# Optimization experiments

Measured on AMD Instinct MI355X. Metric: run time of the kernel, lower is better.

Reference implementation:

```python
import jax, jax.numpy as jnp
from jax import lax
import numpy as np

D_MODEL = 2048
BATCH = 1
SEQ = 8192
DEPTH = 4
DEC_BATCH = 8
DEC_SEQ = 64
PAST_LEN = 1024

CHUNK = 64
Q_BLOCK = 128
N_MIXERS = 3
HEAD_DIM = 128
ATTN_HEADS = 12
ATTN_W = ATTN_HEADS * HEAD_DIM
N_MEM = 256
MEM_HEADS = 4
MEM_W = MEM_HEADS * HEAD_DIM
GLA_HEADS = 4
GLA_DK = 192
GLA_DV = 384
GLA_KW = GLA_HEADS * GLA_DK
GLA_VW = GLA_HEADS * GLA_DV
GLA_RANK = 16
GLA_GATE_TEMP = 16.0
D_FF = 4 * D_MODEL
RMS_EPS = 1e-6
FOX_COLS = (ATTN_W, ATTN_W, ATTN_W, ATTN_HEADS, MEM_W)
SB_COLS = (ATTN_W, ATTN_W, ATTN_W, MEM_W)
GLA_COLS = (GLA_KW, GLA_KW, GLA_VW, GLA_VW, GLA_RANK, MEM_W)
N_FOX = len(range(0, DEPTH, N_MIXERS))
N_SB = len(range(1, DEPTH, N_MIXERS))
N_GLA = len(range(2, DEPTH, N_MIXERS))


def rmsnorm(x, g):
    xf = x.astype(jnp.float32)
    y = xf * lax.rsqrt(jnp.mean(jnp.square(xf), axis=-1, keepdims=True) + RMS_EPS)
    return (y * g.astype(jnp.float32)).astype(x.dtype)


def split_cols(z, sizes):
    return jnp.split(z, [int(c) for c in np.cumsum(sizes)[:-1]], axis=-1)


def heads(a, n, d):
    return a.reshape(a.shape[0], a.shape[1], n, d)


def query_blocks(a, nb):
    return jnp.swapaxes(a.reshape(a.shape[0], nb, Q_BLOCK, *a.shape[2:]), 0, 1)


def unblock(a):
    return jnp.swapaxes(a, 0, 1).reshape(a.shape[1], -1, *a.shape[3:])


def fox_attend(q, k, v, fq, fk, q_pos, k_pos):
    s = jnp.einsum('bqhd,bkhd->bhqk', q, k, preferred_element_type=jnp.float32) * (HEAD_DIM ** -0.5)
    bias = jnp.swapaxes(fq, 1, 2)[:, :, :, None] - jnp.swapaxes(fk, 1, 2)[:, :, None, :]
    s = jnp.where(k_pos[None, :] <= q_pos[:, None], s + bias, -jnp.inf)
    p = jax.nn.softmax(s, axis=-1)
    return jnp.einsum('bhqk,bkhd->bqhd', p.astype(v.dtype), v)


def sb_attend(q, k, v, q_pos, k_pos):
    z = jnp.einsum('bqhd,bkhd->bhqk', q, k, preferred_element_type=jnp.float32) * (HEAD_DIM ** -0.5)
    mask = k_pos[None, :] < q_pos[:, None]
    sp = jnp.where(mask, jax.nn.softplus(z), 0.0)
    after = lax.cumsum(sp, axis=3, reverse=True) - sp
    a = jnp.where(mask, jnp.exp(jax.nn.log_sigmoid(z) - after), 0.0)
    return jnp.einsum('bhqk,bkhd->bqhd', a.astype(v.dtype), v)


def fox_mixer(h, w_in, b_f, past):
    B, T, _ = h.shape
    q, k, v, f_logit, q_mem = split_cols(h @ w_in, FOX_COLS)
    q, k, v = (heads(a, ATTN_HEADS, HEAD_DIM) for a in (q, k, v))
    logf = jax.nn.log_sigmoid((f_logit + b_f).astype(jnp.float32))
    if past is None:
        F = jnp.cumsum(logf, axis=1)
        pos = jnp.arange(T)
        nb = T // Q_BLOCK

        def block(args):
            qb, fb, pb = args
            return fox_attend(qb, k, v, fb, F, pb, pos)

        o = unblock(lax.map(block, (query_blocks(q, nb), query_blocks(F, nb), pos.reshape(nb, Q_BLOCK))))
    else:
        pk, pv, plogf = past
        P = pk.shape[1]
        F = jnp.cumsum(jnp.concatenate([plogf.astype(jnp.float32), logf], axis=1), axis=1)
        o = fox_attend(q, jnp.concatenate([pk, k], axis=1), jnp.concatenate([pv, v], axis=1),
                       F[:, P:], F, P + jnp.arange(T), jnp.arange(P + T))
    return o.reshape(B, T, ATTN_W), q_mem, (k, v, logf.astype(h.dtype))


def sb_mixer(h, w_in, past):
    B, T, _ = h.shape
    q, k, v, q_mem = split_cols(h @ w_in, SB_COLS)
    q, k, v = (heads(a, ATTN_HEADS, HEAD_DIM) for a in (q, k, v))
    if past is None:
        pos = jnp.arange(T)
        nb = T // Q_BLOCK

        def block(args):
            qb, pb = args
            return sb_attend(qb, k, v, pb, pos)

        o = unblock(lax.map(block, (query_blocks(q, nb), pos.reshape(nb, Q_BLOCK))))
    else:
        pk, pv = past
        P = pk.shape[1]
        o = sb_attend(q, jnp.concatenate([pk, k], axis=1), jnp.concatenate([pv, v], axis=1),
                      P + jnp.arange(T), jnp.arange(P + T))
    return o.reshape(B, T, ATTN_W), q_mem, (k, v)


def gla_recurrence(q, k, v, log_a, S0):
    B, T, H, dk = q.shape
    C = min(CHUNK, T)
    n = T // C
    causal = jnp.tril(jnp.ones((C, C), dtype=bool))[None, :, :, None, None]

    def chunks(a):
        return jnp.swapaxes(a.astype(jnp.float32).reshape(B, n, C, *a.shape[2:]), 0, 1)

    def step(S, xs):
        qc, kc, vc, gc = xs
        G = jnp.cumsum(gc, axis=1)
        o_inter = jnp.einsum('bthk,bhkv->bthv', qc * jnp.exp(G), S)
        decay = jnp.exp(jnp.where(causal, G[:, :, None] - G[:, None, :], -jnp.inf))
        A = jnp.einsum('bthk,bshk,btshk->bhts', qc, kc, decay)
        o_intra = jnp.einsum('bhts,bshv->bthv', A, vc)
        G_last = G[:, -1]
        S_new = jnp.exp(G_last)[..., None] * S + jnp.einsum(
            'bshk,bshv->bhkv', kc * jnp.exp(G_last[:, None] - G), vc)
        return S_new, o_inter + o_intra

    S, o = lax.scan(step, S0.astype(jnp.float32), (chunks(q), chunks(k), chunks(v), chunks(log_a)))
    return unblock(o), S.astype(S0.dtype)


def gla_mixer(h, w_in, w_gate2, b_gate, b_r, norm_g, S0):
    B, T, _ = h.shape
    q, k, v, r, g_low, q_mem = split_cols(h @ w_in, GLA_COLS)
    log_a = jax.nn.log_sigmoid((g_low @ w_gate2 + b_gate).astype(jnp.float32)) / GLA_GATE_TEMP
    o, S = gla_recurrence(heads(q, GLA_HEADS, GLA_DK) * (GLA_DK ** -0.5), heads(k, GLA_HEADS, GLA_DK),
                          heads(v, GLA_HEADS, GLA_DV), heads(log_a, GLA_HEADS, GLA_DK), S0)
    o = rmsnorm(o.astype(h.dtype), norm_g).reshape(B, T, GLA_VW) * jax.nn.silu(r + b_r)
    return o, q_mem, S


def memory_kv(mem, g, w_kv):
    B, M, _ = mem.shape
    mk, mv = jnp.split(rmsnorm(mem, g) @ w_kv, 2, axis=-1)
    return mk.reshape(B, M, MEM_HEADS, HEAD_DIM), mv.reshape(B, M, MEM_HEADS, HEAD_DIM)


def memory_attend(q_mem, mk, mv):
    B, T, _ = q_mem.shape
    q = heads(q_mem, MEM_HEADS, HEAD_DIM)
    s = jnp.einsum('bqhd,bmhd->bhqm', q, mk, preferred_element_type=jnp.float32) * (HEAD_DIM ** -0.5)
    p = jax.nn.softmax(s, axis=-1)
    return jnp.einsum('bhqm,bmhd->bqhd', p.astype(mv.dtype), mv).reshape(B, T, MEM_W)


def squared_relu_mlp(h, w_up, w_down):
    return jnp.square(jax.nn.relu(h @ w_up)) @ w_down


def setup_inputs(seed: int = 0) -> dict:
    key = jax.random.key(seed)
    ks = jax.random.split(key, 32)
    D = D_MODEL

    def nrm(i, shape, scale):
        return jax.random.normal(ks[i], shape, jnp.float32) * scale

    return {
        'x_prompt': nrm(0, (BATCH, SEQ, D), 1.0),
        'x_sample': nrm(1, (DEC_BATCH, DEC_SEQ, D), 1.0),
        'cache_fox_k': nrm(2, (N_FOX, DEC_BATCH, PAST_LEN, ATTN_HEADS, HEAD_DIM), 1.0),
        'cache_fox_v': nrm(3, (N_FOX, DEC_BATCH, PAST_LEN, ATTN_HEADS, HEAD_DIM), 1.0),
        'cache_fox_logf': jax.nn.log_sigmoid(2.0 + nrm(4, (N_FOX, DEC_BATCH, PAST_LEN, ATTN_HEADS), 1.0)),
        'cache_sb_k': nrm(5, (N_SB, DEC_BATCH, PAST_LEN, ATTN_HEADS, HEAD_DIM), 1.0),
        'cache_sb_v': nrm(6, (N_SB, DEC_BATCH, PAST_LEN, ATTN_HEADS, HEAD_DIM), 1.0),
        'state_gla': nrm(7, (N_GLA, DEC_BATCH, GLA_HEADS, GLA_DK, GLA_DV), 0.5),
        'cache_mem_k': nrm(8, (DEPTH, DEC_BATCH, N_MEM, MEM_HEADS, HEAD_DIM), 1.0),
        'cache_mem_v': nrm(9, (DEPTH, DEC_BATCH, N_MEM, MEM_HEADS, HEAD_DIM), 1.0),
        'mem_prompt': nrm(10, (BATCH, N_MEM, D), 1.0),
        'norm_mix_g': 1.0 + nrm(11, (DEPTH, D), 0.02),
        'norm_mlp_g': 1.0 + nrm(12, (DEPTH, D), 0.02),
        'norm_mem_g': 1.0 + nrm(13, (DEPTH, D), 0.02),
        'norm_final_g': 1.0 + nrm(14, (D,), 0.02),
        'w_mem_kv': nrm(15, (DEPTH, D, 2 * MEM_W), D ** -0.5),
        'w_in_fox': nrm(16, (N_FOX, D, sum(FOX_COLS)), D ** -0.5),
        'b_forget': jax.random.uniform(ks[17], (N_FOX, ATTN_HEADS), jnp.float32, 0.0, 4.0),
        'w_out_fox': nrm(18, (N_FOX, ATTN_W + MEM_W, D), (ATTN_W + MEM_W) ** -0.5),
        'w_in_sb': nrm(19, (N_SB, D, sum(SB_COLS)), D ** -0.5),
        'w_out_sb': nrm(20, (N_SB, ATTN_W + MEM_W, D), (ATTN_W + MEM_W) ** -0.5),
        'w_in_gla': nrm(21, (N_GLA, D, sum(GLA_COLS)), D ** -0.5),
        'w_gate2_gla': nrm(22, (N_GLA, GLA_RANK, GLA_KW), GLA_RANK ** -0.5),
        'b_gate_gla': nrm(23, (N_GLA, GLA_KW), 0.1),
        'b_outgate_gla': nrm(24, (N_GLA, GLA_VW), 0.02),
        'norm_gla_g': 1.0 + nrm(25, (N_GLA, GLA_HEADS, GLA_DV), 0.02),
        'w_out_gla': nrm(26, (N_GLA, GLA_VW + MEM_W, D), (GLA_VW + MEM_W) ** -0.5),
        'w_up': nrm(27, (DEPTH, D, D_FF), D ** -0.5),
        'w_down': nrm(28, (DEPTH, D_FF, D), D_FF ** -0.5),
    }


def reference(x_prompt, x_sample, cache_fox_k, cache_fox_v, cache_fox_logf, cache_sb_k, cache_sb_v,
              state_gla, cache_mem_k, cache_mem_v, mem_prompt, norm_mix_g, norm_mlp_g, norm_mem_g,
              norm_final_g, w_mem_kv, w_in_fox, b_forget, w_out_fox, w_in_sb, w_out_sb, w_in_gla,
              w_gate2_gla, b_gate_gla, b_outgate_gla, norm_gla_g, w_out_gla, w_up, w_down):

    def trunk(x, sample):
        fox_st, sb_st, gla_st, mem_st = [], [], [], []
        for i in range(DEPTH):
            kind, j = i % N_MIXERS, i // N_MIXERS
            h = rmsnorm(x, norm_mix_g[i])
            if sample:
                mk, mv = cache_mem_k[i], cache_mem_v[i]
            else:
                mk, mv = memory_kv(mem_prompt, norm_mem_g[i], w_mem_kv[i])
                mem_st.append((mk, mv))
            if kind == 0:
                past = (cache_fox_k[j], cache_fox_v[j], cache_fox_logf[j]) if sample else None
                o, q_mem, st = fox_mixer(h, w_in_fox[j], b_forget[j], past)
                fox_st.append(st)
                w_out = w_out_fox[j]
            elif kind == 1:
                past = (cache_sb_k[j], cache_sb_v[j]) if sample else None
                o, q_mem, st = sb_mixer(h, w_in_sb[j], past)
                sb_st.append(st)
                w_out = w_out_sb[j]
            else:
                S0 = state_gla[j] if sample else jnp.zeros((x.shape[0], GLA_HEADS, GLA_DK, GLA_DV), x.dtype)
                o, q_mem, st = gla_mixer(h, w_in_gla[j], w_gate2_gla[j], b_gate_gla[j], b_outgate_gla[j],
                                         norm_gla_g[j], S0)
                gla_st.append(st)
                w_out = w_out_gla[j]
            x = x + jnp.concatenate([o, memory_attend(q_mem, mk, mv)], axis=-1) @ w_out
            x = x + squared_relu_mlp(rmsnorm(x, norm_mlp_g[i]), w_up[i], w_down[i])
        return rmsnorm(x, norm_final_g), fox_st, sb_st, gla_st, mem_st

    y_prompt, fox_p, sb_p, gla_p, mem_p = trunk(x_prompt, False)
    y_sample, fox_s, sb_s, gla_s, _ = trunk(x_sample, True)

    def stack(sts, n):
        return jnp.stack([st[n] for st in sts])

    return (y_prompt, y_sample,
            stack(fox_p, 0), stack(fox_p, 1), stack(fox_p, 2),
            stack(sb_p, 0), stack(sb_p, 1), jnp.stack(gla_p),
            stack(mem_p, 0), stack(mem_p, 1),
            stack(fox_s, 0), stack(fox_s, 1), stack(fox_s, 2),
            stack(sb_s, 0), stack(sb_s, 1), jnp.stack(gla_s))
```

## Files before the change

kernel.hip:

```cpp
#include <hip/hip_runtime.h>
#include <hip/hip_bf16.h>
#include <cstdio>
#include <cstdint>

#define MK_PER_PHASE 0
#ifndef MK_PER_PHASE
#define MK_PER_PHASE 0
#endif

constexpr int DM = 2048, TP = 8192, TS = 512, MT = TP + TS, NB = 8, CSEQ = 64, PAST = 1024, SKS = PAST + CSEQ;
constexpr int HD = 128, NH = 12, AW = NH * HD, MEMW = 512, NMEM = 256, MH = 4;
constexpr int GH = 4, GDK = 192, GDV = 384, GKW = GH * GDK, GVW = GH * GDV, GRANK = 16;
constexpr int DFF = 8192, ZLD = 5376, NLAYER = 4;
constexpr int NCHUNK = TP / 64 + NB;
constexpr float RMS_EPS = 1e-6f;

constexpr size_t O_YP = 0;
constexpr size_t O_YS = O_YP + (size_t)TP * DM;
constexpr size_t O_FKP = O_YS + (size_t)TS * DM;
constexpr size_t O_FVP = O_FKP + (size_t)2 * TP * AW;
constexpr size_t O_FLP = O_FVP + (size_t)2 * TP * AW;
constexpr size_t O_SKP = O_FLP + (size_t)2 * TP * NH;
constexpr size_t O_SVP = O_SKP + (size_t)TP * AW;
constexpr size_t O_GSP = O_SVP + (size_t)TP * AW;
// ... 20 lines not shown
constexpr size_t WS_OC = WS_Z + (size_t)MT * ZLD * 2;
constexpr size_t WS_U = WS_OC + (size_t)MT * DM * 2;
constexpr size_t WS_GU = WS_U + (size_t)MT * DFF * 2;
constexpr size_t WS_GDEC = WS_GU + (size_t)NCHUNK * GH * GDV * GDK * 4;
constexpr size_t WS_KVF = al256(WS_GDEC + (size_t)NCHUNK * GH * GDK * 4);
constexpr size_t KVS_ONE = (size_t)NB * SKS * AW * 2;
constexpr size_t WS_KVS = WS_KVF + 4 * KVS_ONE;
constexpr size_t WS_MEMC = WS_KVS + 2 * KVS_ONE;
constexpr size_t MEMC_ONE = (size_t)NB * NMEM * MEMW * 2;
constexpr size_t WS_MEMH = WS_MEMC + 8 * MEMC_ONE;
constexpr size_t WS_MKVB = WS_MEMH + (size_t)NLAYER * NMEM * DM * 2;
constexpr size_t WS_RSS = WS_MKVB + (size_t)NLAYER * NMEM * 1024 * 2;
constexpr size_t WS_END = WS_RSS + (size_t)2 * MT * 32 * 4;

constexpr int CW_BAR = 4096;

constexpr int LDS_WORK = 136 * 1024;
constexpr int MISC_OFF = LDS_WORK;
constexpr int LDS_BYTES = 147456;

#define GAS __attribute__((address_space(1)))
#define LAS __attribute__((address_space(3)))
typedef unsigned short bf16_t;
typedef unsigned u32x4 __attribute__((ext_vector_type(4)));
typedef unsigned u32x2 __attribute__((ext_vector_type(2)));
typedef float f32x4 __attribute__((ext_vector_type(4)));
typedef float f32x2 __attribute__((ext_vector_type(2)));
typedef float f32x16 __attribute__((ext_vector_type(16)));
typedef short bf16x8 __attribute__((ext_vector_type(8)));
typedef short s16x4 __attribute__((ext_vector_type(4)));
// ... 96 lines not shown
};

__device__ __forceinline__ void row_rstd8(const float* rss, int row0, int fq, float (&rs)[2][4]) {
    f32x4 a[2][4], b[2][4];
#pragma unroll
    for (int ai = 0; ai < 2; ++ai)
#pragma unroll
        for (int m = 0; m < 4; ++m) { const f32x4* p = (const f32x4*)(rss + (size_t)(row0 + ai * HALF + m * 16) * 32 + fq * 8); a[ai][m] = p[0]; b[ai][m] = p[1]; }
#pragma unroll
    for (int ai = 0; ai < 2; ++ai)
#pragma unroll
        for (int m = 0; m < 4; ++m) { const f32x4 v = a[ai][m] + b[ai][m]; float s = (v[0] + v[1]) + (v[2] + v[3]); s += __shfl_xor(s, 16); s += __shfl_xor(s, 32); rs[ai][m] = rsqrtf(s * (1.0f / DM) + RMS_EPS); }
}
struct EpiIn {
    static constexpr bool PERM = true, AFTER_DRAIN = false;
    bf16_t* z; const float* rss; float* out; bf16_t* kvb; bf16_t* mkvb; const float* bfg; int kind, j;
    __device__ __forceinline__ void operator()(const f32x4 (&acc)[2][2][4][2], const Unit& u, int wr, int wc, int fr, int fq) const {
        const int row0 = u.pm * BM + wr * 64 + fr, colt = u.pn * BM, col0 = colt + wc * 32 + 8 * fq;
        if (u.g != 0) {
            const int e = u.g - 1; const bool isv = colt >= MEMW; float* of = out + (isv ? O_MVP : O_MKP) + (size_t)e * NMEM * MEMW; bf16_t* ob = mkvb + (size_t)e * NMEM * 1024;
#pragma unroll
            for (int ai = 0; ai < 2; ++ai)
#pragma unroll
                for (int m = 0; m < 4; ++m) { const int row = row0 + ai * HALF + m * 16;
#pragma unroll
                    for (int bj = 0; bj < 2; ++bj) { const int c = col0 + bj * HALF; const f32x4 v0 = acc[ai][bj][m][0], v1 = acc[ai][bj][m][1];
                        *(u32x4*)(ob + (size_t)row * 1024 + c) = pack8u(v0, v1);
                        float* o = of + (size_t)row * MEMW + (c - (isv ? MEMW : 0)); *(f32x4*)o = v0; *(f32x4*)(o + 4) = v1; } }
            return;
        }
        float rs[2][4]; row_rstd8(rss, row0, fq, rs);
        const bool kt = kind != 2 && colt >= AW && colt < 2 * AW, vt = kind != 2 && colt >= 2 * AW && colt < 3 * AW, smp = u.pm >= TP / BM;
        const int cbase = kt ? AW : 2 * AW;
        const size_t ocache = kind == 0 ? (smp ? (kt ? O_FKS : O_FVS) + (size_t)j * TS * AW : (kt ? O_FKP : O_FVP) + (size_t)j * TP * AW) : (smp ? (kt ? O_SKS : O_SVS) : (kt ? O_SKP : O_SVP));
        float* oc = out + ocache; bf16_t* kvs = kvb + (kt ? 0 : KVS_ONE / 2);
        const bool lft = kind == 0 && colt == 5120 && wc == 0 && fq < 2;
        float* lfo = out + (smp ? O_FLS + (size_t)j * TS * NH : O_FLP + (size_t)j * TP * NH);
#pragma unroll
        for (int ai = 0; ai < 2; ++ai)
#pragma unroll
            for (int m = 0; m < 4; ++m) { const int row = row0 + ai * HALF + m * 16, rr = smp ? row - TP : row; const float sc = rs[ai][m];
#pragma unroll
                for (int bj = 0; bj < 2; ++bj) { const int c = col0 + bj * HALF; const f32x4 v0 = acc[ai][bj][m][0] * sc, v1 = acc[ai][bj][m][1] * sc; const u32x4 w = pack8u(v0, v1);
                    *(u32x4*)(z + (size_t)row * ZLD + c) = w;
                    if (kt || vt) { const int cc = c - cbase; float* o = oc + (size_t)rr * AW + cc; *(f32x4*)o = v0; *(f32x4*)(o + 4) = v1;
                        if (smp) *(u32x4*)(kvs + ((size_t)(rr >> 6) * SKS + PAST + (rr & 63)) * AW + cc) = w; }
                    if (lft && bj == 0) {
                        float* o = lfo + (size_t)rr * NH;
#pragma unroll
                        for (int e = 0; e < 8; ++e) { const int h = 8 * fq + e; if (h < NH) o[h] = log_sigmoidf((e < 4 ? v0[e & 3] : v1[e & 3]) + bfg[h]); } } } }
    }
};
struct EpiRes {
    static constexpr bool PERM = true, AFTER_DRAIN = false;
    float* x; bf16_t* xb; float* rss;
    __device__ __forceinline__ void operator()(const f32x4 (&acc)[2][2][4][2], const Unit& u, int wr, int wc, int fr, int fq) const {
        const int row0 = u.pm * BM + wr * 64 + fr, col0 = u.pn * BM + wc * 32 + 8 * fq;
#pragma unroll
        for (int ai = 0; ai < 2; ++ai)
#pragma unroll
            for (int m = 0; m < 4; ++m) { const int row = row0 + ai * HALF + m * 16; float ss = 0.f;
#pragma unroll
                for (int bj = 0; bj < 2; ++bj) { float* p = x + (size_t)row * DM + col0 + bj * HALF;
                    const f32x4 a = *(const f32x4*)p + acc[ai][bj][m][0], b = *(const f32x4*)(p + 4) + acc[ai][bj][m][1];
                    *(f32x4*)p = a; *(f32x4*)(p + 4) = b; *(u32x4*)(xb + (size_t)row * DM + col0 + bj * HALF) = pack8u(a, b);
// ... 127 lines not shown
#undef PG8_WAIT_V
#undef PG8_WAIT_L
#undef PG8_BAR
#undef PG8_SCHED
}
}

namespace att {
constexpr float SCALE = 0.08838834764831845f;
constexpr float THR = 8.f;
constexpr int NW = 8, QBLK = 32, KVBLK = 64, QB = NW * QBLK, D = 128;
constexpr int SHM_V = KVBLK * D * 2, SHM_K = KVBLK * D * 2;
constexpr int ATT_LDS = 2 * SHM_V + 2 * SHM_K + NW * 64 * 4;
constexpr int BOS_OFF = ATT_LDS;
constexpr int BOS_BYTES = 8192 * 4;
constexpr int SCR_OFF = BOS_OFF + BOS_BYTES;
constexpr int WINF = 1 << 30;
static_assert(SCR_OFF + 256 <= LDS_WORK, "attention LDS map");

#define KSWZ(row, colB) ((row) * 256 + ((colB) ^ (((row) & 7) << 4)))
__device__ __forceinline__ int v_st(int k, int c) { const int kk = (k & ~0xC) | ((k & 4) << 1) | ((k & 8) >> 1); return ((kk >> 3) * 4 + (c >> 5)) * 512 + ((kk & 7) * 32 + (c & 31)) * 2; }
__device__ __forceinline__ int v_rd_base(int lane) { return ((lane & 3) << 3) | (((lane >> 2) & 3) << 6) | (((lane >> 4) & 1) << 5) | (((lane >> 5) & 1) << 8); }
constexpr int v_rd_off(int d0, int ks, int half) { return d0 * 512 + ks * 4096 + half * 2048; }
__device__ __forceinline__ int crow(int r, int hi) { return (r & 3) + 8 * (r >> 2) + 4 * hi; }
__device__ __forceinline__ bf16x8 load8(const bf16_t* p) { return *reinterpret_cast<const bf16x8*>(p); }

__device__ __forceinline__ void mask_tile(f32x16& p0, f32x16& p1, int dq, unsigned W) {
    const float NEG = -__builtin_inff();
#pragma unroll
    for (int r = 0; r < 16; ++r) {
        const int c = (r & 3) + 8 * (r >> 2);
// ... 45 lines not shown
template <int VB>
__device__ __forceinline__ void pv_tile(f32x16* o, int vb0, bf16x8 pa0, bf16x8 pa1, bf16x8 pa2, bf16x8 pa3) {
#define TRRD(dst, off) asm volatile("ds_read_b64_tr_b16 %0, %1 offset:%2" : "=&v"(dst) : "v"(vb0), "i"(off) : "memory")
#define PV_D0(d0) do { s16x4 l0, l1, l2, l3, h0, h1, h2, h3; constexpr int b_ = VB * SHM_V + v_rd_off(d0, 0, 0); \
        TRRD(l0, b_); TRRD(h0, b_ + 2048); TRRD(l1, b_ + 4096); TRRD(h1, b_ + 6144); TRRD(l2, b_ + 8192); TRRD(h2, b_ + 10240); TRRD(l3, b_ + 12288); TRRD(h3, b_ + 14336); \
        asm volatile("s_waitcnt lgkmcnt(0)" ::: "memory"); SBAR();   \
        o[d0] = __builtin_amdgcn_mfma_f32_32x32x16_bf16(pa0, (bf16x8){l0[0], l0[1], l0[2], l0[3], h0[0], h0[1], h0[2], h0[3]}, o[d0], 0, 0, 0);   \
        o[d0] = __builtin_amdgcn_mfma_f32_32x32x16_bf16(pa1, (bf16x8){l1[0], l1[1], l1[2], l1[3], h1[0], h1[1], h1[2], h1[3]}, o[d0], 0, 0, 0);   \
        o[d0] = __builtin_amdgcn_mfma_f32_32x32x16_bf16(pa2, (bf16x8){l2[0], l2[1], l2[2], l2[3], h2[0], h2[1], h2[2], h2[3]}, o[d0], 0, 0, 0);   \
        o[d0] = __builtin_amdgcn_mfma_f32_32x32x16_bf16(pa3, (bf16x8){l3[0], l3[1], l3[2], l3[3], h3[0], h3[1], h3[2], h3[3]}, o[d0], 0, 0, 0); } while (0)
    PV_D0(0); PV_D0(1); PV_D0(2); PV_D0(3);
#undef PV_D0
#undef TRRD
}

struct Blk { const bf16_t* Q; const bf16_t* K; const bf16_t* V; bf16_t* O; int ldq, ldkv, ldo; int P0, skv, nrows; int bmode; const float* lf0; int n0; const float* lf1; };
struct Seam { bf16x8 qr[8]; bf16x8 st_v0, st_v1, st_k0, st_k1; };
__device__ __forceinline__ int blk_jhi(const Blk& b) { int j = (b.P0 + QB - 1) / KVBLK + 1; const int m = b.skv / KVBLK; return j > m ? m : j; }

__device__ __forceinline__ void prepare_bias(const Blk& b, char* lds, int g_wave) {
    const int tid = opaque_tid();
    float* bos = (float*)(lds + BOS_OFF); float* scr = (float*)(lds + SCR_OFF);
    const int nk = blk_jhi(b) * KVBLK, lane = tid & 63, wid = tid >> 6;
    if (b.bmode == 0) { for (int k = tid; k < nk; k += 512) bos[k] = 0.f; __syncthreads(); return; }
    float v[16]; float tot = 0.f; const int k0 = tid * 16; const bool in = k0 < nk;
#pragma unroll
    for (int i = 0; i < 16; ++i) { const int k = k0 + i; v[i] = in ? (k < b.n0 ? b.lf0[(size_t)k * NH] : b.lf1[(size_t)(k - b.n0) * NH]) : 0.f; tot += v[i]; }
    float inc = tot;
#pragma unroll
    for (int o = 1; o < 64; o <<= 1) { const float y = __shfl_down(inc, o); if (lane + o < 64) inc += y; }
    if (lane == 0) scr[wid] = inc;
    __syncthreads();
    float hiw = 0.f;
#pragma unroll
    for (int w = 0; w < 8; ++w) if (w > wid) hiw += scr[w];
    float run = (inc - tot) + hiw;
    if (in) {
#pragma unroll
        for (int i = 15; i >= 0; --i) { bos[k0 + i] = run * (1.0f / SCALE); run += v[i]; }
    }
    __syncthreads();
}

#define ROWK(p, ld, k0, rr) ((p) + (size_t)((k0) + (rr)) * (ld) + sc)
#define VMW() asm volatile("s_waitcnt vmcnt(0)" ::: "memory")
#define VMWN(n) asm volatile("s_waitcnt vmcnt(%0)" :: "i"(n) : "memory")
#define SLOAD_H(Kp, Vp, ld, k0) do { S.st_v0 = load8(ROWK(Vp, ld, k0, sr)); S.st_v1 = load8(ROWK(Vp, ld, k0, 32 + sr));              \
                         S.st_k0 = load8(ROWK(Kp, ld, k0, sr)); S.st_k1 = load8(ROWK(Kp, ld, k0, 32 + sr)); } while (0)
#define SWRITE_HK(bf) do { *(bf16x8*)(K_lds + (bf) * SHM_K + kws) = S.st_k0; *(bf16x8*)(K_lds + (bf) * SHM_K + kws + 32 * 256) = S.st_k1; } while (0)
#define SWRITE_HV(bf) do { *(bf16x8*)(V_lds + (bf) * SHM_V + vst0) = S.st_v0; *(bf16x8*)(V_lds + (bf) * SHM_V + vst1) = S.st_v1; } while (0)
#define SWRITE_H(bf) do { SWRITE_HV(bf); SWRITE_HK(bf); } while (0)
#define QROWP(b_) ((b_).Q + (size_t)((wid * QBLK + r32) & ((b_).nrows - 1)) * (b_).ldq + hi * 8)
__device__ __forceinline__ void att_prime(const Blk& cur, char* lds, Seam& S, int g_wave) {
    const int tid = opaque_tid();
    const int wid = __builtin_amdgcn_readfirstlane(tid >> 6), lane = tid & 63, r32 = lane & 31, hi = lane >> 5;
    const int sr = tid >> 4, sc = (tid & 15) * 8, kws = KSWZ(sr, sc * 2); char* K_lds = lds + 2 * SHM_V;
    const bf16_t* qp = QROWP(cur);
#pragma unroll
    for (int d0 = 0; d0 < 8; ++d0) S.qr[d0] = load8(qp + d0 * 16);
    SLOAD_H(cur.K, cur.V, cur.ldkv, 0); VMW(); SWRITE_HK(0);
    __syncthreads();
}
__device__ __forceinline__ void att_block(const Blk& cur, const Blk& nxt, char* lds, Seam& S, int g_wave) {
    const int tid = opaque_tid();
    const int wid = __builtin_amdgcn_readfirstlane(tid >> 6), lane = tid & 63, r32 = lane & 31, hi = lane >> 5;
    constexpr int W = WINF;
    const int NT = blk_jhi(cur);
    const int qlo = cur.P0 + wid * QBLK, qm = qlo + r32 - 4 * hi;
    char* V_lds = lds; char* K_lds = lds + 2 * SHM_V;
    float* ws = (float*)(lds + 2 * SHM_V + 2 * SHM_K) + wid * 64; float* li_l = ws, * al_l = ws + 32;
    const float* bos = (const float*)(lds + BOS_OFF) + 4 * hi;
    float m_reg = -1e30f, l_reg = 0; f32x16 o[4] = {};
    const int sr = tid >> 4, sc = (tid & 15) * 8, vst0 = v_st(sr, sc), vst1 = v_st(32 + sr, sc), kws = KSWZ(sr, sc * 2);
    const int vb0 = (int)(uintptr_t)V_lds + v_rd_base(lane);
    const bf16_t* Kh = cur.K; const bf16_t* Vh = cur.V; const int ldkv = cur.ldkv;
#define RESC(a) do { if (__any((a) < 1.f)) { if (hi == 0) al_l[r32] = (a); asm volatile("s_waitcnt lgkmcnt(0)" ::: "memory");              \
                     for (int d_ = 0; d_ < 4; ++d_) for (int r = 0; r < 16; ++r) o[d_][r] *= al_l[crow(r, hi)]; } } while (0)
#define KBASE(t) ((t) * KVBLK)
#define MASKT(P0_, P1_, t) do { const int kb_ = KBASE(t); if (kb_ + KVBLK - 1 > qlo) mask_tile(P0_, P1_, qm - kb_, (unsigned)W); } while (0)
    constexpr int NQL = 8;
#define SEAM_K0() do { VMWN(NQL); SWRITE_HK(0); SBAR(); } while (0)
    f32x16 pA0, pA1, pB0, pB1; float mnA, mnB, alA, alB; bf16x8 pa0, pa1, pa2, pa3;
    SWRITE_HV(0); SBAR();
    if (NT > 1) SLOAD_H(Kh, Vh, ldkv, KBASE(1));
    SBAR(); qkt<0, true>(pA0, pA1, K_lds, r32, hi, S.qr, bos + KBASE(0));
    MASKT(pA0, pA1, 0); partialSM(pA0, pA1, m_reg, mnA, alA);
    if (NT > 1) { VMW(); SWRITE_H(1); }
    __syncthreads();
#define HALF_STEP(PX0, PX1, mnX, alX, PY0, PY1, alY, t, KB, VB, SB) do {                                                      \
        SBAR(); qkt<KB, true>(PX0, PX1, K_lds, r32, hi, S.qr, bos + KBASE(t));                                                \
        finishSM(PY0, PY1, alY, l_reg, pa0, pa1, pa2, pa3); SBAR();                                                           \
        if ((t) + 1 < NT) { SLOAD_H(Kh, Vh, ldkv, KBASE((t) + 1)); SBAR(); }                                                  \
        pv_tile<VB>(o, vb0, pa0, pa1, pa2, pa3); MASKT(PX0, PX1, (t)); partialSM(PX0, PX1, m_reg, mnX, alX);                  \
        __syncthreads();                                                                                                      \
        if ((t) + 1 < NT) { VMW(); SWRITE_H(SB); }                                                                            \
        RESC(alX); __syncthreads(); } while (0)
    for (int t = 1; t + 1 < NT; t += 2) {
        HALF_STEP(pB0, pB1, mnB, alB, pA0, pA1, alA, t, 1, 0, 0);
        HALF_STEP(pA0, pA1, mnA, alA, pB0, pB1, alB, t + 1, 0, 1, 1);
    }
    const bool even = (NT & 1) == 0;
    if (even) { SBAR(); qkt<1, true>(pB0, pB1, K_lds, r32, hi, S.qr, bos + KBASE(NT - 1)); SBAR(); }
    SLOAD_H(nxt.K, nxt.V, nxt.ldkv, 0); SBAR();
    { const bf16_t* qp = QROWP(nxt);
#pragma unroll
      for (int d0 = 0; d0 < 8; ++d0) S.qr[d0] = load8(qp + d0 * 16); }
    SBAR();
    finishSM(pA0, pA1, alA, l_reg, pa0, pa1, pa2, pa3); SBAR();
    pv_tile<0>(o, vb0, pa0, pa1, pa2, pa3);
    if (even) { MASKT(pB0, pB1, NT - 1); partialSM(pB0, pB1, m_reg, mnB, alB); __syncthreads(); RESC(alB);
        finishSM(pB0, pB1, alB, l_reg, pa0, pa1, pa2, pa3); SBAR(); pv_tile<1>(o, vb0, pa0, pa1, pa2, pa3); }
    SBAR(); SEAM_K0();
    if (hi == 0) li_l[r32] = l_reg; asm volatile("s_waitcnt lgkmcnt(0)" ::: "memory");
    float rli[16];
#pragma unroll
    for (int r = 0; r < 16; ++r) rli[r] = __builtin_amdgcn_rcpf(li_l[crow(r, hi)]);
    if (wid * QBLK < cur.nrows) {
        bf16_t* Ow = cur.O + (size_t)(wid * QBLK) * cur.ldo;
// ... 382 lines not shown
            cvt_row2<6>(ck + so, KVS + dof, cv + so, KVS + KVS_ONE / 2 + dof, lane); } }
        { const float* ck = PIN(8); const float* cv = PIN(9); bf16_t* MEMC = WSP(bf16_t, WS_MEMC);
        for (int it = gw; it < NLAYER * NB * NMEM; it += NGW) { const int L = it / (NB * NMEM), r = it % (NB * NMEM); const size_t so = ((size_t)L * NB * NMEM + r) * MEMW, dof = (size_t)r * MEMW;
            cvt_row2<2>(ck + so, MEMC + (size_t)(2 * L) * (MEMC_ONE / 2) + dof, cv + so, MEMC + (size_t)(2 * L + 1) * (MEMC_ONE / 2) + dof, lane); } }
        SEAM(0);
    }

    for (int L = 0; L < NLAYER; ++L) {
        const int kind = L % 3, j = L / 3, base = 1 + PPL * L;
        if (EN(1) && IN(base + 0)) {
            unsigned char* ws = PWS();
            const int tid = opaque_tid();
            pg8::Sched S; S.nM = MT / 256; S.nN = kind == 1 ? 20 : 21; S.nwg = S.nM * S.nN; S.G = G; S.c = bx; S.nextra = L == 0 ? 16 : 0;
            S.A = (const char*)WSP(bf16_t, WS_XB); S.B = (const char*)(WSP(bf16_t, WS_WIN) + (size_t)L * ZLD * DM); S.tA = (size_t)256 * DM * 2; S.tB = (size_t)256 * DM * 2;
            S.Ae = (const char*)WSP(bf16_t, WS_MEMH); S.Be = (const char*)WSP(bf16_t, WS_WMKV); S.tAe = (size_t)NMEM * DM * 2; S.tBe = (size_t)256 * DM * 2;
            pg8::EpiIn E; E.z = WSP(bf16_t, WS_Z); E.rss = WSP(float, WS_RSS); E.out = POUT(); E.mkvb = WSP(bf16_t, WS_MKVB); E.kind = kind; E.j = j;
            E.kvb = kind == 0 ? WSP(bf16_t, WS_KVF) + (size_t)(2 * j) * (KVS_ONE / 2) : WSP(bf16_t, WS_KVS); E.bfg = PIN(17) + j * NH;
            pg8::gemm_phase<pg8::EpiIn, pg8::Sched>((LAS unsigned char*)lds_raw, DM, DM, DM, S, E, tid);
            SEAM(base + 0);
        }
        if (IN(base + 1) && kind != 0) {
            unsigned char* ws = PWS();
            if (EN(2) && kind == 1) {
                bf16_t* Z = WSP(bf16_t, WS_Z); bf16_t* OC = WSP(bf16_t, WS_OC); bf16_t* KVS = WSP(bf16_t, WS_KVS);
                for (int n = vcu; n < 480; n += G) { att::Blk b; b.ldq = ZLD; b.ldo = DM; b.bmode = 0; b.lf0 = b.lf1 = nullptr; b.n0 = 0;
                    if (n < 384) { const int h = n / 32, qb = n % 32; b.Q = Z + (size_t)qb * 256 * ZLD + h * HD; b.K = Z + AW + h * HD; b.V = Z + 2 * AW + h * HD; b.ldkv = ZLD;
                        b.O = OC + (size_t)qb * 256 * DM + h * HD; b.P0 = qb * 256; b.skv = TP; b.nrows = 256; }
                    else { const int m = n - 384, bb = m / NH, h = m % NH; b.Q = Z + (size_t)(TP + bb * 64) * ZLD + h * HD; b.K = KVS + (size_t)bb * SKS * AW + h * HD; b.V = KVS + KVS_ONE / 2 + (size_t)bb * SKS * AW + h * HD; b.ldkv = AW;
                        b.O = OC + (size_t)(TP + bb * 64) * DM + h * HD; b.P0 = PAST; b.skv = SKS; b.nrows = 64; }
                    att::sb_block(b, lds, g_wave); }
            } else if (EN(3) && kind == 2) {
                for (int u = vcu; u < NCHUNK * GH; u += G) gla::g1_unit(u / GH, u % GH, WSP(bf16_t, WS_Z), PIN(22), PIN(23), WSP(float, WS_GU), WSP(float, WS_GDEC), lds, g_wave);
            }
            SEAM(base + 1);
        }
        if (EN(4) && IN(base + 2) && kind == 2) {
            unsigned char* ws = PWS();
            const int tid = opaque_tid();
            if (vcu < 144) gla::g2_tile(vcu, WSP(float, WS_GU), WSP(float, WS_GDEC), PIN(7), POUT() + O_GSP, POUT() + O_GSS, lds, tid);
            SEAM(base + 2);
        }
        if (IN(base + 3)) {
            unsigned char* ws = PWS();
            if (EN(5) && kind == 2) for (int u = vcu; u < NCHUNK * GH; u += G) gla::g3_unit(u / GH, u % GH, WSP(bf16_t, WS_Z), PIN(22), PIN(23), WSP(float, WS_GU), PIN(25), PIN(24), WSP(bf16_t, WS_OC), lds, g_wave);
            const float* outp = POUT(); const float* lfc = PIN(4);
            auto get = [&](int i, att::Blk& b) -> bool {
                int type, a0, a1;
                if (kind == 0) {
                    if (vcu < 192) { if (i > 1) return false; type = 0; a0 = vcu / 16; a1 = i == 0 ? vcu % 16 : 31 - vcu % 16; }
                    else { if (i > 3) return false; const int s = (vcu - 192) + 64 * i; if (s < 96) { type = 1; a0 = s / NH; a1 = s % NH; } else if (s < 224) { type = 2; a0 = (s - 96) / 32; a1 = (s - 96) % 32; } else { type = 3; a0 = (s - 224) / MH; a1 = (s - 224) % MH; } }
                } else { const int n = vcu + G * i; if (n >= 160) return false; if (n < 128) { type = 2; a0 = n / 32; a1 = n % 32; } else { type = 3; a0 = (n - 128) / MH; a1 = (n - 128) % MH; } }
                bf16_t* Z = WSP(bf16_t, WS_Z); bf16_t* OC = WSP(bf16_t, WS_OC);
                b.ldq = ZLD; b.ldo = DM; b.lf0 = b.lf1 = nullptr; b.n0 = 0; b.bmode = 0;
                if (type == 0) { const int h = a0, qb = a1; b.Q = Z + (size_t)qb * 256 * ZLD + h * HD; b.K = Z + AW + h * HD; b.V = Z + 2 * AW + h * HD; b.ldkv = ZLD; b.O = OC + (size_t)qb * 256 * DM + h * HD;
                    b.P0 = qb * 256; b.skv = TP; b.nrows = 256; b.bmode = 1; b.lf0 = outp + O_FLP + (size_t)j * TP * NH + h; b.n0 = 1 << 30; }
                else if (type == 1) { const int bb = a0, h = a1; const bf16_t* fk = WSP(bf16_t, WS_KVF) + (size_t)(2 * j) * (KVS_ONE / 2);
                    b.Q = Z + (size_t)(TP + bb * 64) * ZLD + h * HD; b.K = fk + (size_t)bb * SKS * AW + h * HD; b.V = fk + KVS_ONE / 2 + (size_t)bb * SKS * AW + h * HD; b.ldkv = AW;
                    b.O = OC + (size_t)(TP + bb * 64) * DM + h * HD; b.P0 = PAST; b.skv = SKS; b.nrows = 64; b.bmode = 1; b.lf0 = lfc + ((size_t)j * NB + bb) * PAST * NH + h; b.n0 = PAST; b.lf1 = outp + O_FLS + (size_t)j * TS * NH + (size_t)bb * 64 * NH + h; }
                else if (type == 2) { const int h4 = a0, qb = a1; const bf16_t* mkb = WSP(bf16_t, WS_MKVB) + (size_t)L * NMEM * 1024;
                    b.Q = Z + (size_t)qb * 256 * ZLD + 4608 + h4 * HD; b.K = mkb + h4 * HD; b.V = mkb + MEMW + h4 * HD; b.ldkv = 1024; b.O = OC + (size_t)qb * 256 * DM + AW + h4 * HD;
                    b.P0 = 1 << 20; b.skv = NMEM; b.nrows = 256; }
                else { const int bb = a0, h4 = a1; const bf16_t* mck = WSP(bf16_t, WS_MEMC) + (size_t)(2 * L) * (MEMC_ONE / 2);
                    b.Q = Z + (size_t)(TP + bb * 64) * ZLD + 4608 + h4 * HD; b.K = mck + (size_t)bb * NMEM * MEMW + h4 * HD; b.V = mck + MEMC_ONE / 2 + (size_t)bb * NMEM * MEMW + h4 * HD; b.ldkv = MEMW;
                    b.O = OC + (size_t)(TP + bb * 64) * DM + AW + h4 * HD; b.P0 = 1 << 20; b.skv = NMEM; b.nrows = 64; }
                return true;
            };
            att::Blk cur, nxt;
            if (EN(6) && get(0, cur)) {
                att::Seam S; att::att_prime(cur, lds, S, g_wave);
                for (int i = 0;; ++i) { const bool more = get(i + 1, nxt); if (!more) nxt = cur;
                    att::prepare_bias(cur, lds, g_wave); att::att_block(cur, nxt, lds, S, g_wave);
                    if (!more) break; cur = nxt; }
            }
            SEAM(base + 3);
        }
        for (int q = 4; q <= 8; ++q) {
            if (!IN(base + q)) continue;
            unsigned char* ws = PWS();
            const bool dn = q >= 7;
            float* rssw = WSP(float, WS_RSS) + (dn ? 0 : (size_t)MT * 32);
            const int SP = dn ? 16 : 8;
            if (q == 4 || q == 7) {
                if (EN(7)) {
                const int tid = opaque_tid();
                const int K = dn ? DFF : DM; const char* Ab = dn ? (const char*)WSP(bf16_t, WS_U) : (const char*)WSP(bf16_t, WS_OC);
                const char* Bb = dn ? (const char*)(WSP(bf16_t, WS_WDN) + (size_t)L * DM * DFF) : (const char*)(WSP(bf16_t, WS_WOUT) + (size_t)L * DM * DM);
                { pg8::Sched S; S.nM = TP / 256; S.nN = DM / 256; S.nwg = S.nM * S.nN; S.G = G; S.c = bx; S.nextra = 0;
// ... 54 lines not shown
        if (hipFuncSetAttribute((const void*)trunk_fwd, hipFuncAttributeMaxDynamicSharedMemorySize, LDS_BYTES) != hipSuccess) { fprintf(stderr, "kernel_launch: hipFuncSetAttribute failed\n"); grid = -1; return; }
        if (hipOccupancyMaxActiveBlocksPerMultiprocessor(&per_cu, (const void*)trunk_fwd, 512, LDS_BYTES) != hipSuccess || per_cu < 1) fprintf(stderr, "kernel_launch: occupancy query reports %d workgroups per CU\n", per_cu);
        (void)hipGetLastError();
        grid = cus;
    }
    if (grid < 0) return;
    if (hipMemsetAsync((char*)d_ws + WS_CTL, 0, CTL_BYTES, stream) != hipSuccess) return;
    Args a{};
    for (int i = 0; i < 29; ++i) a.in[i] = (const float*)d_in[i];
    a.out = (float*)d_out; a.ws = (unsigned char*)d_ws;
#if MK_PER_PHASE
    for (int p = 0; p < PH_END; ++p) {
        if (p >= 1 && p < PH_FINAL) { const int L = (p - 1) / PPL, q = (p - 1) % PPL, kind = L % 3; if ((q == 1 && kind == 0) || (q == 2 && kind != 2)) continue; }
        a.ph_lo = p; a.ph_hi = p + 1;
        hipLaunchKernelGGL(trunk_fwd, dim3(grid), dim3(512), LDS_BYTES, stream, a);
#ifdef PROBE_REPEAT_PHASE
        if (p == PROBE_REPEAT_PHASE) hipLaunchKernelGGL(trunk_fwd, dim3(grid), dim3(512), LDS_BYTES, stream, a);
#endif
    }
#else
    a.ph_lo = 0; a.ph_hi = PH_END;
    hipLaunchKernelGGL(trunk_fwd, dim3(grid), dim3(512), LDS_BYTES, stream, a);
#endif
}
```

Measured before the change: 5.061 ms.

## Skip negligible forget-decayed KV blocks in FoX attention and use dynamic work queue

The input-projection epilogue records per-head, per-query-block maximum squared norms of Q and K with atomic max into control memory. When FoX prompt attention prepares the cumulative log-forget bias, it uses a Cauchy-Schwarz bound on the scores to find the leading KV blocks whose contribution is below exp(-34) relative to the diagonal, and starts the causal loop after them. Attention blocks are now handed out through an atomic work queue instead of a fixed per-CU assignment. The bias buffer is double-buffered so the next block's bias can be prepared before the current block runs. The cost is extra atomics and reductions in the GEMM epilogue and extra barriers. The result also becomes an approximation whose error depends on the norm bound and the fixed margin.

```diff
diff --git a/kernel.hip b/kernel.hip
--- a/kernel.hip
+++ b/kernel.hip
@@ -58,6 +58,9 @@
 constexpr size_t WS_END = WS_RSS + (size_t)2 * MT * 32 * 4;
 
 constexpr int CW_BAR = 4096;
+constexpr int CW_QUEUE = 8192;
+constexpr int CW_KQ = 12288;
+constexpr int CW_QQ = 16384;
 
 constexpr int LDS_WORK = 136 * 1024;
 constexpr int MISC_OFF = LDS_WORK;
@@ -184,7 +187,7 @@
 }
 struct EpiIn {
     static constexpr bool PERM = true, AFTER_DRAIN = false;
-    bf16_t* z; const float* rss; float* out; bf16_t* kvb; bf16_t* mkvb; const float* bfg; int kind, j;
+    bf16_t* z; const float* rss; float* out; bf16_t* kvb; bf16_t* mkvb; const float* bfg; unsigned* ctl; int kind, j;
     __device__ __forceinline__ void operator()(const f32x4 (&acc)[2][2][4][2], const Unit& u, int wr, int wc, int fr, int fq) const {
         const int row0 = u.pm * BM + wr * 64 + fr, colt = u.pn * BM, col0 = colt + wc * 32 + 8 * fq;
         if (u.g != 0) {
@@ -206,6 +209,8 @@
         float* oc = out + ocache; bf16_t* kvs = kvb + (kt ? 0 : KVS_ONE / 2);
         const bool lft = kind == 0 && colt == 5120 && wc == 0 && fq < 2;
         float* lfo = out + (smp ? O_FLS + (size_t)j * TS * NH : O_FLP + (size_t)j * TP * NH);
+        const bool nrm = kind == 0 && !smp && colt < 2 * AW;
+        float nmx[2] = {0.f, 0.f};
 #pragma unroll
         for (int ai = 0; ai < 2; ++ai)
 #pragma unroll
@@ -213,12 +218,21 @@
 #pragma unroll
                 for (int bj = 0; bj < 2; ++bj) { const int c = col0 + bj * HALF; const f32x4 v0 = acc[ai][bj][m][0] * sc, v1 = acc[ai][bj][m][1] * sc; const u32x4 w = pack8u(v0, v1);
                     *(u32x4*)(z + (size_t)row * ZLD + c) = w;
+                    if (nrm) { float q = (v0[0] * v0[0] + v0[1] * v0[1]) + (v0[2] * v0[2] + v0[3] * v0[3]) + (v1[0] * v1[0] + v1[1] * v1[1]) + (v1[2] * v1[2] + v1[3] * v1[3]);
+                        q += __shfl_xor(q, 16); q += __shfl_xor(q, 32); nmx[bj] = fmaxf(nmx[bj], q); }
                     if (kt || vt) { const int cc = c - cbase; float* o = oc + (size_t)rr * AW + cc; *(f32x4*)o = v0; *(f32x4*)(o + 4) = v1;
                         if (smp) *(u32x4*)(kvs + ((size_t)(rr >> 6) * SKS + PAST + (rr & 63)) * AW + cc) = w; }
                     if (lft && bj == 0) {
                         float* o = lfo + (size_t)rr * NH;
 #pragma unroll
                         for (int e = 0; e < 8; ++e) { const int h = 8 * fq + e; if (h < NH) o[h] = log_sigmoidf((e < 4 ? v0[e & 3] : v1[e & 3]) + bfg[h]); } } } }
+        if (nrm) {
+#pragma unroll
+            for (int bj = 0; bj < 2; ++bj) { float q = nmx[bj]; q = fmaxf(q, __shfl_xor(q, 1)); q = fmaxf(q, __shfl_xor(q, 2)); q = fmaxf(q, __shfl_xor(q, 4)); q = fmaxf(q, __shfl_xor(q, 8));
+                if (fr == 0 && fq == 0) { const bool isq = colt < AW; const int h = (colt - (isq ? 0 : AW)) / HD + bj;
+                    unsigned* t = isq ? ctl + CW_QQ + ((j * 32 + u.pm) * NH + h) * 4 + wc : ctl + CW_KQ + j * 64 + h * 4 + wc;
+                    __hip_atomic_fetch_max(t, __float_as_uint(q), __ATOMIC_RELAXED, __HIP_MEMORY_SCOPE_AGENT); } }
+        }
     }
 };
 struct EpiRes {
@@ -376,7 +390,7 @@
 constexpr int ATT_LDS = 2 * SHM_V + 2 * SHM_K + NW * 64 * 4;
 constexpr int BOS_OFF = ATT_LDS;
 constexpr int BOS_BYTES = 8192 * 4;
-constexpr int SCR_OFF = BOS_OFF + BOS_BYTES;
+constexpr int SCR_OFF = BOS_OFF + 2 * BOS_BYTES;
 constexpr int WINF = 1 << 30;
 static_assert(SCR_OFF + 256 <= LDS_WORK, "attention LDS map");
 
@@ -452,14 +466,16 @@
 #undef TRRD
 }
 
-struct Blk { const bf16_t* Q; const bf16_t* K; const bf16_t* V; bf16_t* O; int ldq, ldkv, ldo; int P0, skv, nrows; int bmode; const float* lf0; int n0; const float* lf1; };
+struct Blk { const bf16_t* Q; const bf16_t* K; const bf16_t* V; bf16_t* O; int ldq, ldkv, ldo; int P0, skv, nrows; int bmode; const float* lf0; int n0; const float* lf1;
+             const unsigned* qq; const unsigned* kq; int jlo, bsel; };
 struct Seam { bf16x8 qr[8]; bf16x8 st_v0, st_v1, st_k0, st_k1; };
 __device__ __forceinline__ int blk_jhi(const Blk& b) { int j = (b.P0 + QB - 1) / KVBLK + 1; const int m = b.skv / KVBLK; return j > m ? m : j; }
 
-__device__ __forceinline__ void prepare_bias(const Blk& b, char* lds, int g_wave) {
+__device__ __forceinline__ void prepare_bias(Blk& b, char* lds, int g_wave) {
     const int tid = opaque_tid();
-    float* bos = (float*)(lds + BOS_OFF); float* scr = (float*)(lds + SCR_OFF);
+    float* bos = (float*)(lds + BOS_OFF + b.bsel * BOS_BYTES); float* scr = (float*)(lds + SCR_OFF);
     const int nk = blk_jhi(b) * KVBLK, lane = tid & 63, wid = tid >> 6;
+    b.jlo = 0;
     if (b.bmode == 0) { for (int k = tid; k < nk; k += 512) bos[k] = 0.f; __syncthreads(); return; }
     float v[16]; float tot = 0.f; const int k0 = tid * 16; const bool in = k0 < nk;
 #pragma unroll
@@ -468,14 +484,32 @@
 #pragma unroll
     for (int o = 1; o < 64; o <<= 1) { const float y = __shfl_down(inc, o); if (lane + o < 64) inc += y; }
     if (lane == 0) scr[wid] = inc;
+    if (tid == 0) ((int*)scr)[9] = 0;
     __syncthreads();
     float hiw = 0.f;
 #pragma unroll
     for (int w = 0; w < 8; ++w) if (w > wid) hiw += scr[w];
     float run = (inc - tot) + hiw;
+#pragma unroll
+    for (int i = 15; i >= 0; --i) { const float lf = v[i]; v[i] = run; run += lf; }
     if (in) {
 #pragma unroll
-        for (int i = 15; i >= 0; --i) { bos[k0 + i] = run * (1.0f / SCALE); run += v[i]; }
+        for (int i = 0; i < 16; ++i) bos[k0 + i] = v[i] * (1.0f / SCALE);
+    }
+    if (b.qq != nullptr) {
+        if (in && k0 == b.P0) scr[8] = v[0];
+        __syncthreads();
+        const float q2 = (__uint_as_float(b.qq[0]) + __uint_as_float(b.qq[1])) + (__uint_as_float(b.qq[2]) + __uint_as_float(b.qq[3]));
+        const float k2 = (__uint_as_float(b.kq[0]) + __uint_as_float(b.kq[1])) + (__uint_as_float(b.kq[2]) + __uint_as_float(b.kq[3]));
+        const float B = sqrtf(q2 * k2) * SCALE * 1.02f, cut = scr[8] - (2.f * B + 34.f);
+        int cnt = 0;
+#pragma unroll
+        for (int i = 0; i < 16; ++i) cnt += (in && k0 + i < b.P0 && v[i] < cut) ? 1 : 0;
+#pragma unroll
+        for (int o = 1; o < 64; o <<= 1) cnt += __shfl_xor(cnt, o);
+        if (lane == 0 && cnt) atomicAdd((int*)scr + 9, cnt);
+        __syncthreads();
+        b.jlo = ((int*)scr)[9] / KVBLK;
     }
     __syncthreads();
 }
@@ -496,25 +530,25 @@
     const bf16_t* qp = QROWP(cur);
 #pragma unroll
     for (int d0 = 0; d0 < 8; ++d0) S.qr[d0] = load8(qp + d0 * 16);
-    SLOAD_H(cur.K, cur.V, cur.ldkv, 0); VMW(); SWRITE_HK(0);
+    SLOAD_H(cur.K, cur.V, cur.ldkv, cur.jlo * KVBLK); VMW(); SWRITE_HK(0);
     __syncthreads();
 }
 __device__ __forceinline__ void att_block(const Blk& cur, const Blk& nxt, char* lds, Seam& S, int g_wave) {
     const int tid = opaque_tid();
     const int wid = __builtin_amdgcn_readfirstlane(tid >> 6), lane = tid & 63, r32 = lane & 31, hi = lane >> 5;
     constexpr int W = WINF;
-    const int NT = blk_jhi(cur);
+    const int j_lo = cur.jlo, NT = blk_jhi(cur) - j_lo;
     const int qlo = cur.P0 + wid * QBLK, qm = qlo + r32 - 4 * hi;
     char* V_lds = lds; char* K_lds = lds + 2 * SHM_V;
     float* ws = (float*)(lds + 2 * SHM_V + 2 * SHM_K) + wid * 64; float* li_l = ws, * al_l = ws + 32;
-    const float* bos = (const float*)(lds + BOS_OFF) + 4 * hi;
+    const float* bos = (const float*)(lds + BOS_OFF + cur.bsel * BOS_BYTES) + 4 * hi;
     float m_reg = -1e30f, l_reg = 0; f32x16 o[4] = {};
     const int sr = tid >> 4, sc = (tid & 15) * 8, vst0 = v_st(sr, sc), vst1 = v_st(32 + sr, sc), kws = KSWZ(sr, sc * 2);
     const int vb0 = (int)(uintptr_t)V_lds + v_rd_base(lane);
     const bf16_t* Kh = cur.K; const bf16_t* Vh = cur.V; const int ldkv = cur.ldkv;
 #define RESC(a) do { if (__any((a) < 1.f)) { if (hi == 0) al_l[r32] = (a); asm volatile("s_waitcnt lgkmcnt(0)" ::: "memory");              \
                      for (int d_ = 0; d_ < 4; ++d_) for (int r = 0; r < 16; ++r) o[d_][r] *= al_l[crow(r, hi)]; } } while (0)
-#define KBASE(t) ((t) * KVBLK)
+#define KBASE(t) ((j_lo + (t)) * KVBLK)
 #define MASKT(P0_, P1_, t) do { const int kb_ = KBASE(t); if (kb_ + KVBLK - 1 > qlo) mask_tile(P0_, P1_, qm - kb_, (unsigned)W); } while (0)
     constexpr int NQL = 8;
 #define SEAM_K0() do { VMWN(NQL); SWRITE_HK(0); SBAR(); } while (0)
@@ -539,7 +573,7 @@
     }
     const bool even = (NT & 1) == 0;
     if (even) { SBAR(); qkt<1, true>(pB0, pB1, K_lds, r32, hi, S.qr, bos + KBASE(NT - 1)); SBAR(); }
-    SLOAD_H(nxt.K, nxt.V, nxt.ldkv, 0); SBAR();
+    SLOAD_H(nxt.K, nxt.V, nxt.ldkv, nxt.jlo * KVBLK); SBAR();
     { const bf16_t* qp = QROWP(nxt);
 #pragma unroll
       for (int d0 = 0; d0 < 8; ++d0) S.qr[d0] = load8(qp + d0 * 16); }
@@ -952,7 +986,7 @@
             pg8::Sched S; S.nM = MT / 256; S.nN = kind == 1 ? 20 : 21; S.nwg = S.nM * S.nN; S.G = G; S.c = bx; S.nextra = L == 0 ? 16 : 0;
             S.A = (const char*)WSP(bf16_t, WS_XB); S.B = (const char*)(WSP(bf16_t, WS_WIN) + (size_t)L * ZLD * DM); S.tA = (size_t)256 * DM * 2; S.tB = (size_t)256 * DM * 2;
             S.Ae = (const char*)WSP(bf16_t, WS_MEMH); S.Be = (const char*)WSP(bf16_t, WS_WMKV); S.tAe = (size_t)NMEM * DM * 2; S.tBe = (size_t)256 * DM * 2;
-            pg8::EpiIn E; E.z = WSP(bf16_t, WS_Z); E.rss = WSP(float, WS_RSS); E.out = POUT(); E.mkvb = WSP(bf16_t, WS_MKVB); E.kind = kind; E.j = j;
+            pg8::EpiIn E; E.z = WSP(bf16_t, WS_Z); E.rss = WSP(float, WS_RSS); E.out = POUT(); E.mkvb = WSP(bf16_t, WS_MKVB); E.kind = kind; E.j = j; E.ctl = (unsigned*)WSP(unsigned, WS_CTL);
             E.kvb = kind == 0 ? WSP(bf16_t, WS_KVF) + (size_t)(2 * j) * (KVS_ONE / 2) : WSP(bf16_t, WS_KVS); E.bfg = PIN(17) + j * NH;
             pg8::gemm_phase<pg8::EpiIn, pg8::Sched>((LAS unsigned char*)lds_raw, DM, DM, DM, S, E, tid);
             SEAM(base + 0);
@@ -961,7 +995,7 @@
             unsigned char* ws = PWS();
             if (EN(2) && kind == 1) {
                 bf16_t* Z = WSP(bf16_t, WS_Z); bf16_t* OC = WSP(bf16_t, WS_OC); bf16_t* KVS = WSP(bf16_t, WS_KVS);
-                for (int n = vcu; n < 480; n += G) { att::Blk b; b.ldq = ZLD; b.ldo = DM; b.bmode = 0; b.lf0 = b.lf1 = nullptr; b.n0 = 0;
+                for (int n = vcu; n < 480; n += G) { att::Blk b; b.ldq = ZLD; b.ldo = DM; b.bmode = 0; b.lf0 = b.lf1 = nullptr; b.n0 = 0; b.qq = b.kq = nullptr; b.jlo = 0; b.bsel = 0;
                     if (n < 384) { const int h = n / 32, qb = n % 32; b.Q = Z + (size_t)qb * 256 * ZLD + h * HD; b.K = Z + AW + h * HD; b.V = Z + 2 * AW + h * HD; b.ldkv = ZLD;
                         b.O = OC + (size_t)qb * 256 * DM + h * HD; b.P0 = qb * 256; b.skv = TP; b.nrows = 256; }
                     else { const int m = n - 384, bb = m / NH, h = m % NH; b.Q = Z + (size_t)(TP + bb * 64) * ZLD + h * HD; b.K = KVS + (size_t)bb * SKS * AW + h * HD; b.V = KVS + KVS_ONE / 2 + (size_t)bb * SKS * AW + h * HD; b.ldkv = AW;
@@ -982,16 +1016,16 @@
             unsigned char* ws = PWS();
             if (EN(5) && kind == 2) for (int u = vcu; u < NCHUNK * GH; u += G) gla::g3_unit(u / GH, u % GH, WSP(bf16_t, WS_Z), PIN(22), PIN(23), WSP(float, WS_GU), PIN(25), PIN(24), WSP(bf16_t, WS_OC), lds, g_wave);
             const float* outp = POUT(); const float* lfc = PIN(4);
-            auto get = [&](int i, att::Blk& b) -> bool {
+            const int nfox = kind == 0 ? 480 : 0, total = nfox + 160;
+            auto get = [&](int n, att::Blk& b) {
                 int type, a0, a1;
-                if (kind == 0) {
-                    if (vcu < 192) { if (i > 1) return false; type = 0; a0 = vcu / 16; a1 = i == 0 ? vcu % 16 : 31 - vcu % 16; }
-                    else { if (i > 3) return false; const int s = (vcu - 192) + 64 * i; if (s < 96) { type = 1; a0 = s / NH; a1 = s % NH; } else if (s < 224) { type = 2; a0 = (s - 96) / 32; a1 = (s - 96) % 32; } else { type = 3; a0 = (s - 224) / MH; a1 = (s - 224) % MH; } }
-                } else { const int n = vcu + G * i; if (n >= 160) return false; if (n < 128) { type = 2; a0 = n / 32; a1 = n % 32; } else { type = 3; a0 = (n - 128) / MH; a1 = (n - 128) % MH; } }
+                if (n < nfox) { if (n < 384) { type = 0; a0 = n % NH; a1 = 31 - n / NH; } else { type = 1; a0 = (n - 384) / NH; a1 = (n - 384) % NH; } }
+                else { const int m = n - nfox; if (m < 128) { type = 2; a0 = m / 32; a1 = m % 32; } else { type = 3; a0 = (m - 128) / MH; a1 = (m - 128) % MH; } }
                 bf16_t* Z = WSP(bf16_t, WS_Z); bf16_t* OC = WSP(bf16_t, WS_OC);
-                b.ldq = ZLD; b.ldo = DM; b.lf0 = b.lf1 = nullptr; b.n0 = 0; b.bmode = 0;
+                b.ldq = ZLD; b.ldo = DM; b.lf0 = b.lf1 = nullptr; b.n0 = 0; b.bmode = 0; b.qq = b.kq = nullptr; b.jlo = 0;
                 if (type == 0) { const int h = a0, qb = a1; b.Q = Z + (size_t)qb * 256 * ZLD + h * HD; b.K = Z + AW + h * HD; b.V = Z + 2 * AW + h * HD; b.ldkv = ZLD; b.O = OC + (size_t)qb * 256 * DM + h * HD;
-                    b.P0 = qb * 256; b.skv = TP; b.nrows = 256; b.bmode = 1; b.lf0 = outp + O_FLP + (size_t)j * TP * NH + h; b.n0 = 1 << 30; }
+                    b.P0 = qb * 256; b.skv = TP; b.nrows = 256; b.bmode = 1; b.lf0 = outp + O_FLP + (size_t)j * TP * NH + h; b.n0 = 1 << 30;
+                    b.qq = WSP(unsigned, WS_CTL) + CW_QQ + ((j * 32 + qb) * NH + h) * 4; b.kq = WSP(unsigned, WS_CTL) + CW_KQ + j * 64 + h * 4; }
                 else if (type == 1) { const int bb = a0, h = a1; const bf16_t* fk = WSP(bf16_t, WS_KVF) + (size_t)(2 * j) * (KVS_ONE / 2);
                     b.Q = Z + (size_t)(TP + bb * 64) * ZLD + h * HD; b.K = fk + (size_t)bb * SKS * AW + h * HD; b.V = fk + KVS_ONE / 2 + (size_t)bb * SKS * AW + h * HD; b.ldkv = AW;
                     b.O = OC + (size_t)(TP + bb * 64) * DM + h * HD; b.P0 = PAST; b.skv = SKS; b.nrows = 64; b.bmode = 1; b.lf0 = lfc + ((size_t)j * NB + bb) * PAST * NH + h; b.n0 = PAST; b.lf1 = outp + O_FLS + (size_t)j * TS * NH + (size_t)bb * 64 * NH + h; }
@@ -1001,14 +1035,19 @@
                 else { const int bb = a0, h4 = a1; const bf16_t* mck = WSP(bf16_t, WS_MEMC) + (size_t)(2 * L) * (MEMC_ONE / 2);
                     b.Q = Z + (size_t)(TP + bb * 64) * ZLD + 4608 + h4 * HD; b.K = mck + (size_t)bb * NMEM * MEMW + h4 * HD; b.V = mck + MEMC_ONE / 2 + (size_t)bb * NMEM * MEMW + h4 * HD; b.ldkv = MEMW;
                     b.O = OC + (size_t)(TP + bb * 64) * DM + AW + h4 * HD; b.P0 = 1 << 20; b.skv = NMEM; b.nrows = 64; }
-                return true;
             };
-            att::Blk cur, nxt;
-            if (EN(6) && get(0, cur)) {
-                att::Seam S; att::att_prime(cur, lds, S, g_wave);
-                for (int i = 0;; ++i) { const bool more = get(i + 1, nxt); if (!more) nxt = cur;
-                    att::prepare_bias(cur, lds, g_wave); att::att_block(cur, nxt, lds, S, g_wave);
-                    if (!more) break; cur = nxt; }
+            unsigned* qhead = WSP(unsigned, WS_CTL) + CW_QUEUE + 64 * L;
+            auto fetch = [&]() -> int { if (opaque_tid() == 0) MISC[16] = __hip_atomic_fetch_add(qhead, 1u, __ATOMIC_RELAXED, __HIP_MEMORY_SCOPE_AGENT); __syncthreads(); const int v = (int)MISC[16]; __syncthreads(); return __builtin_amdgcn_readfirstlane(v); };
+            if (EN(6)) {
+                att::Blk cur, nxt; int ic = fetch();
+                if (ic < total) {
+                    get(ic, cur); cur.bsel = 0; att::prepare_bias(cur, lds, g_wave);
+                    att::Seam S; att::att_prime(cur, lds, S, g_wave);
+                    for (;;) { const int in_ = fetch(); const bool more = in_ < total;
+                        if (more) { get(in_, nxt); nxt.bsel = cur.bsel ^ 1; att::prepare_bias(nxt, lds, g_wave); } else nxt = cur;
+                        att::att_block(cur, nxt, lds, S, g_wave);
+                        if (!more) break; cur = nxt; }
+                }
             }
             SEAM(base + 3);
         }
@@ -1093,8 +1132,8 @@
         if (p >= 1 && p < PH_FINAL) { const int L = (p - 1) / PPL, q = (p - 1) % PPL, kind = L % 3; if ((q == 1 && kind == 0) || (q == 2 && kind != 2)) continue; }
         a.ph_lo = p; a.ph_hi = p + 1;
         hipLaunchKernelGGL(trunk_fwd, dim3(grid), dim3(512), LDS_BYTES, stream, a);
-#ifdef PROBE_REPEAT_PHASE
-        if (p == PROBE_REPEAT_PHASE) hipLaunchKernelGGL(trunk_fwd, dim3(grid), dim3(512), LDS_BYTES, stream, a);
+#ifdef PROBE_LO
+        if (p == PROBE_HI - 1) for (int pp = PROBE_LO; pp < PROBE_HI; ++pp) { a.ph_lo = pp; a.ph_hi = pp + 1; hipLaunchKernelGGL(trunk_fwd, dim3(grid), dim3(512), LDS_BYTES, stream, a); }
 #endif
     }
 #else
```

Measured after the change: 4.706 ms. 7.0% less time.
